# Kernel optimization log

Hardware: AMD Instinct MI355X
Metric: run time of the kernel (lower is better)

Reference implementation:

```python
"""Hybrid streaming-encoder trunk.

DEPTH layers, each: RMSNorm -> one combined input projection whose columns are split among four
parallel token mixers (A: chunk-band attention with clipped relative-position bias, B: multi-head latent
attention with decoupled rotary key, C: forgetting attention, D: Conformer convolution module) ->
per-branch projection to D_MODEL -> per-channel sigmoid-gated sum -> output projection -> residual;
then RMSNorm -> squared-ReLU MLP -> residual. A final RMSNorm closes the trunk.

Inputs: x (BATCH, SEQ, D_MODEL) float32, positions (BATCH, SEQ) int32 (absolute stream positions, used
by the rotary key of mixer B), per-layer parameters stacked on a leading DEPTH axis.
Output: (BATCH, SEQ, D_MODEL).
"""
import jax, jax.numpy as jnp
from jax import lax
import numpy as np

D_MODEL = 1024
BATCH = 4
SEQ = 4096
DEPTH = 2

CHUNK = 64
Q_BLOCK = 128
HEAD_DIM = 64
NORM_EPS = 1e-6

A_HEADS = 4
A_W = A_HEADS * HEAD_DIM
A_LEFT_CHUNKS = 8
A_MAX_REL = 128

B_HEADS = 4
B_Q_LORA = 256
B_KV_LORA = 128
B_NOPE = 64
B_ROPE = 32
B_V = 64
ROPE_THETA = 10000.0

C_HEADS = 4
C_W = C_HEADS * HEAD_DIM
FORGET_BIAS_MEAN = 3.0

CONV_CH = 256
CONV_K = 31

N_BRANCH = 4
BRANCH_W = 256
D_FF = 4 * D_MODEL

IN_SPLITS = (A_W, A_W, A_W,
             B_Q_LORA, B_KV_LORA, B_ROPE,
             C_W, C_W, C_W, C_HEADS,
             CONV_CH, CONV_CH)
IN_COLS = sum(IN_SPLITS)


def _normal(key, shape, scale):
    return scale * jax.random.normal(key, shape, jnp.float32)


def rms_norm(x, g):
    xf = x.astype(jnp.float32)
    y = xf * lax.rsqrt(jnp.mean(xf * xf, axis=-1, keepdims=True) + NORM_EPS)
    return (y * g.astype(jnp.float32)).astype(x.dtype)


def layer_norm(x, g, b):
    xf = x.astype(jnp.float32)
    mu = jnp.mean(xf, axis=-1, keepdims=True)
    xc = xf - mu
    var = jnp.mean(xc * xc, axis=-1, keepdims=True)
    y = xc * lax.rsqrt(var + NORM_EPS) * g.astype(jnp.float32) + b.astype(jnp.float32)
    return y.astype(x.dtype)


def apply_rope(x, positions):
    half = x.shape[-1] // 2
    inv_freq = 1.0 / (ROPE_THETA ** (jnp.arange(half, dtype=jnp.float32) / half))
    ang = positions.astype(jnp.float32)[..., None] * inv_freq
    if x.ndim == 4:
        ang = ang[:, :, None, :]
    cos, sin = jnp.cos(ang), jnp.sin(ang)
    xf = x.astype(jnp.float32)
    x1, x2 = xf[..., :half], xf[..., half:]
    return jnp.concatenate([x1 * cos - x2 * sin, x2 * cos + x1 * sin], axis=-1).astype(x.dtype)


def chunk_band_attention(q, k, v, rel_table):
    """Each chunk of CHUNK queries attends to its own chunk and the A_LEFT_CHUNKS previous chunks.
    q, k, v: (B, S, H, D); rel_table: (H, 2*A_MAX_REL+1). Returns (B, S, H, D)."""
    b, s, h, d = q.shape
    nc = s // CHUNK
    w = A_LEFT_CHUNKS + 1
    qc = q.reshape(b, nc, CHUNK, h, d)

    def band(t):
        tc = t.reshape(b, nc, CHUNK, h, t.shape[-1])
        tp = jnp.pad(tc, ((0, 0), (A_LEFT_CHUNKS, 0), (0, 0), (0, 0), (0, 0)))
        return jnp.concatenate([tp[:, j:j + nc] for j in range(w)], axis=2)

    kb, vb = band(k), band(v)
    key_chunk = jnp.arange(nc)[:, None] + jnp.arange(w)[None, :] - A_LEFT_CHUNKS
    valid = jnp.repeat(key_chunk >= 0, CHUNK, axis=1)
    rel = (jnp.arange(CHUNK)[:, None] + A_LEFT_CHUNKS * CHUNK) - jnp.arange(w * CHUNK)[None, :]
    rel_idx = jnp.clip(rel, -A_MAX_REL, A_MAX_REL) + A_MAX_REL
    bias = rel_table[:, rel_idx].astype(jnp.float32)
    scores = jnp.einsum('bcqhd,bckhd->bchqk', qc, kb).astype(jnp.float32) * (d ** -0.5)
    scores = scores + bias[None, None]
    scores = jnp.where(valid[None, :, None, None, :], scores, -jnp.inf)
    p = jax.nn.softmax(scores, axis=-1).astype(v.dtype)
    out = jnp.einsum('bchqk,bckhd->bcqhd', p, vb)
    return out.reshape(b, s, h, -1)


def block_causal_attention(q, k, v, causal_unit, log_forget_cum=None):
    """Dense softmax attention swept in Q_BLOCK query blocks. Key s is visible to query t iff
    s // causal_unit <= t // causal_unit (causal_unit=CHUNK: chunk-causal, 1: per-frame causal).
    If log_forget_cum (B, S, H) is given, logits get F[t] - F[s] = sum_{s<j<=t} log f_j.
    q, k: (B, S, H, Dk); v: (B, S, H, Dv). Returns (B, S, H, Dv)."""
    b, s, h, dk = q.shape
    nb = s // Q_BLOCK
    scale = dk ** -0.5
    key_unit = jnp.arange(s) // causal_unit
    qb = q.reshape(b, nb, Q_BLOCK, h, dk).swapaxes(0, 1)
    starts = jnp.arange(nb) * Q_BLOCK

    def attend(q_blk, start, f_blk):
        sc = jnp.einsum('bqhd,bkhd->bhqk', q_blk, k).astype(jnp.float32) * scale
        if f_blk is not None:
            f_k = log_forget_cum.transpose(0, 2, 1)[:, :, None, :]
            sc = sc + f_blk.transpose(0, 2, 1)[..., None] - f_k
        q_unit = (start + jnp.arange(Q_BLOCK)) // causal_unit
        mask = key_unit[None, :] <= q_unit[:, None]
        sc = jnp.where(mask[None, None], sc, -jnp.inf)
        p = jax.nn.softmax(sc, axis=-1).astype(v.dtype)
        return jnp.einsum('bhqk,bkhd->bqhd', p, v)

    if log_forget_cum is None:
        out = lax.map(lambda xs: attend(xs[0], xs[1], None), (qb, starts))
    else:
        fb = log_forget_cum.reshape(b, nb, Q_BLOCK, h).swapaxes(0, 1)
        out = lax.map(lambda xs: attend(xs[0], xs[1], xs[2]), (qb, starts, fb))
    return out.swapaxes(0, 1).reshape(b, s, h, -1)


def hybrid_layer(x, positions, g_mix, w_in, w_gate, b_gate, rel_bias, g_q_lat, w_uq, g_kv_lat, w_ukv,
                 b_forget, w_dw, b_dw, g_conv_ln, b_conv_ln, w_branch, w_o, g_ffn, w_up, w_down):
    b, s, _ = x.shape
    h = rms_norm(x, g_mix)
    split_points = [int(i) for i in np.cumsum(IN_SPLITS)[:-1]]
    (a_q, a_k, a_v, b_qlat, b_kvlat, b_krope,
     c_q, c_k, c_v, c_f, d_val, d_gate) = jnp.split(h @ w_in, split_points, axis=-1)

    def heads(t, n):
        return t.reshape(b, s, n, -1)

    out_a = chunk_band_attention(heads(a_q, A_HEADS), heads(a_k, A_HEADS), heads(a_v, A_HEADS), rel_bias)

    q = (rms_norm(b_qlat, g_q_lat) @ w_uq).reshape(b, s, B_HEADS, B_NOPE + B_ROPE)
    q = jnp.concatenate([q[..., :B_NOPE], apply_rope(q[..., B_NOPE:], positions)], axis=-1)
    kv = (rms_norm(b_kvlat, g_kv_lat) @ w_ukv).reshape(b, s, B_HEADS, B_NOPE + B_V)
    k_rot = apply_rope(b_krope, positions)
    k = jnp.concatenate([kv[..., :B_NOPE],
                         jnp.broadcast_to(k_rot[:, :, None, :], (b, s, B_HEADS, B_ROPE))], axis=-1)
    out_b = block_causal_attention(q, k, kv[..., B_NOPE:], CHUNK)

    log_f = jax.nn.log_sigmoid(c_f.astype(jnp.float32) + b_forget.astype(jnp.float32))
    f_cum = jnp.cumsum(log_f, axis=1)
    out_c = block_causal_attention(heads(c_q, C_HEADS), heads(c_k, C_HEADS), heads(c_v, C_HEADS), 1, f_cum)

    u = d_val * jax.nn.sigmoid(d_gate)
    u = lax.conv_general_dilated(u, w_dw[:, None, :], window_strides=(1,), padding=[(CONV_K - 1, 0)],
                                 dimension_numbers=('NWC', 'WIO', 'NWC'),
                                 feature_group_count=CONV_CH) + b_dw
    out_d = jax.nn.silu(layer_norm(u, g_conv_ln, b_conv_ln))

    branches = jnp.stack([out_a.reshape(b, s, BRANCH_W), out_b.reshape(b, s, BRANCH_W),
                          out_c.reshape(b, s, BRANCH_W), out_d], axis=2)
    proj = jnp.einsum('bsnc,ncd->bsnd', branches, w_branch)
    gates = jax.nn.sigmoid(h @ w_gate + b_gate).reshape(b, s, N_BRANCH, D_MODEL)
    x = x + jnp.sum(gates * proj, axis=2) @ w_o

    hf = rms_norm(x, g_ffn)
    x = x + jnp.square(jax.nn.relu(hf @ w_up)) @ w_down
    return x


def setup_inputs(seed: int = 0) -> dict:
    key = jax.random.key(seed)
    ks = jax.random.split(key, 24)
    L = DEPTH
    x = _normal(ks[0], (BATCH, SEQ, D_MODEL), 1.0)
    offset = jax.random.randint(ks[1], (BATCH, 1), 0, 4 * SEQ, dtype=jnp.int32)
    positions = offset + jnp.arange(SEQ, dtype=jnp.int32)[None, :]
    return dict(
        x=x,
        positions=positions,
        g_mix=1.0 + _normal(ks[2], (L, D_MODEL), 0.05),
        w_in=_normal(ks[3], (L, D_MODEL, IN_COLS), D_MODEL ** -0.5),
        w_gate=_normal(ks[4], (L, D_MODEL, N_BRANCH * D_MODEL), D_MODEL ** -0.5),
        b_gate=_normal(ks[5], (L, N_BRANCH * D_MODEL), 0.02),
        rel_bias=_normal(ks[6], (L, A_HEADS, 2 * A_MAX_REL + 1), 0.2),
        g_q_lat=1.0 + _normal(ks[7], (L, B_Q_LORA), 0.05),
        w_uq=_normal(ks[8], (L, B_Q_LORA, B_HEADS * (B_NOPE + B_ROPE)), B_Q_LORA ** -0.5),
        g_kv_lat=1.0 + _normal(ks[9], (L, B_KV_LORA), 0.05),
        w_ukv=_normal(ks[10], (L, B_KV_LORA, B_HEADS * (B_NOPE + B_V)), B_KV_LORA ** -0.5),
        b_forget=FORGET_BIAS_MEAN + _normal(ks[11], (L, C_HEADS), 0.5),
        w_dw=_normal(ks[12], (L, CONV_K, CONV_CH), CONV_K ** -0.5),
        b_dw=_normal(ks[13], (L, CONV_CH), 0.02),
        g_conv_ln=1.0 + _normal(ks[14], (L, CONV_CH), 0.05),
        b_conv_ln=_normal(ks[15], (L, CONV_CH), 0.02),
        w_branch=_normal(ks[16], (L, N_BRANCH, BRANCH_W, D_MODEL), BRANCH_W ** -0.5),
        w_o=_normal(ks[17], (L, D_MODEL, D_MODEL), D_MODEL ** -0.5),
        g_ffn=1.0 + _normal(ks[18], (L, D_MODEL), 0.05),
        w_up=_normal(ks[19], (L, D_MODEL, D_FF), D_MODEL ** -0.5),
        w_down=_normal(ks[20], (L, D_FF, D_MODEL), D_FF ** -0.5),
        g_final=1.0 + _normal(ks[21], (D_MODEL,), 0.05),
    )


def reference(x, positions, g_mix, w_in, w_gate, b_gate, rel_bias, g_q_lat, w_uq, g_kv_lat, w_ukv,
              b_forget, w_dw, b_dw, g_conv_ln, b_conv_ln, w_branch, w_o, g_ffn, w_up, w_down, g_final):
    for l in range(DEPTH):
        x = hybrid_layer(x, positions, g_mix[l], w_in[l], w_gate[l], b_gate[l], rel_bias[l],
                         g_q_lat[l], w_uq[l], g_kv_lat[l], w_ukv[l], b_forget[l], w_dw[l], b_dw[l],
                         g_conv_ln[l], b_conv_ln[l], w_branch[l], w_o[l], g_ffn[l], w_up[l], w_down[l])
    return rms_norm(x, g_final)
```

## Files before the change

### kernel.hip

```cpp
#include <hip/hip_runtime.h>
#include <hip/hip_cooperative_groups.h>
#include <cstdio>
#include <cstdint>
namespace cg = cooperative_groups;

#define LAS __attribute__((address_space(3)))
typedef unsigned short bf16_t;
typedef short bf16x8 __attribute__((ext_vector_type(8)));
typedef short s16x4 __attribute__((ext_vector_type(4)));
typedef float f32x4 __attribute__((ext_vector_type(4)));
typedef float f32x16 __attribute__((ext_vector_type(16)));
typedef unsigned u32x4 __attribute__((ext_vector_type(4)));
typedef unsigned u32x2 __attribute__((ext_vector_type(2)));
typedef float f32x2_t __attribute__((ext_vector_type(2)));
typedef __bf16 bf16x2_t __attribute__((ext_vector_type(2)));

constexpr int NB = 4, SEQ = 4096, DM = 1024, TOK = NB * SEQ, DFF = 4096, INC = 2468, PLD = 2560;
constexpr int C_AQ = 0, C_AK = 256, C_AV = 512, C_BQL = 768, C_BKVL = 1024, C_BKR = 1152, C_CQ = 1184, C_CK = 1440, C_CV = 1696, C_CF = 1952, C_DV = 1956, C_DG = 2212;
constexpr float LOG2E = 1.4426950408889634f;
constexpr float EPS = 1e-6f;
constexpr size_t MiB = 1u << 20;
constexpr size_t WS_W1T = 4 * MiB, WS_W2T = 12 * MiB, WS_XN = 20 * MiB, WS_PROJ = 52 * MiB, WS_XA = 52 * MiB, WS_H = 116 * MiB;
constexpr size_t WS_QKVB = 132 * MiB, WS_MIXED = 132 * MiB, WS_BR = 164 * MiB, WS_LAT = 196 * MiB, WS_U = 208 * MiB;
constexpr size_t WS_WINT = 216 * MiB, WS_WGT = 221 * MiB, WS_WLT = 229 * MiB, WS_WBT = 230 * MiB, WS_WOT = 238 * MiB;
constexpr size_t WS_CTL = 244 * MiB, WS_FCUM = 244 * MiB + 256 * 1024, WS_KROT = 245 * MiB, WS_END = 256 * MiB;
constexpr size_t WS_WINT1 = 251 * MiB, WS_WLT1 = 0;
constexpr size_t WS_ROWSS = 246 * MiB, ROWSS_STRIDE = (size_t)TOK * 16;
constexpr int LDS_RINV = 131072 + 1024 + 16384;
constexpr int LDS_BYTES = LDS_RINV + 1024;

struct Args {
    const float* x; const int* pos; const float* g_mix; const float* w_in; const float* w_gate; const float* b_gate; const float* rel_bias;
    const float* g_q_lat; const float* w_uq; const float* g_kv_lat; const float* w_ukv; const float* b_forget; const float* w_dw; const float* b_dw;
    const float* g_conv_ln; const float* b_conv_ln; const float* w_branch; const float* w_o; const float* g_ffn; const float* w_up; const float* w_down; const float* g_final;
    float* out; unsigned char* ws;
};

typedef const __attribute__((address_space(4))) Args* cargs_t;
__device__ __forceinline__ cargs_t get_args() { cargs_t p = (cargs_t)__builtin_amdgcn_kernarg_segment_ptr(); asm volatile("" : "+s"(p)); return p; }
__device__ __forceinline__ int fresh_tid() { int t = threadIdx.x; asm volatile("" : "+v"(t)); return t; }
__device__ __forceinline__ float bf2f(unsigned short b) { return __uint_as_float((unsigned)b << 16); }
__device__ __forceinline__ unsigned pk2(float lo, float hi) { f32x2_t v = {lo, hi}; bf16x2_t b = __builtin_convertvector(v, bf16x2_t); return __builtin_bit_cast(unsigned, b); }
__device__ __forceinline__ float lo_f(unsigned w) { return __uint_as_float(w << 16); }
__device__ __forceinline__ float hi_f(unsigned w) { return __uint_as_float(w & 0xffff0000u); }
__device__ __forceinline__ float wave_sum(float v) {
#pragma unroll
    for (int o = 1; o < 64; o <<= 1) v += __shfl_xor(v, o);
    return v;
}
__device__ __forceinline__ float sigmoidf_(float x) { return 1.0f / (1.0f + __expf(-x)); }
#define LDS_WAIT() asm volatile("s_waitcnt lgkmcnt(0)" ::: "memory")
__device__ __forceinline__ float row_rinv(const float* slots, int row, int fq) {
    const f32x4 a = *(const f32x4*)(slots + (size_t)row * 16 + 4 * fq);
    float s = (a.x + a.y) + (a.z + a.w);
    s += __shfl_xor(s, 16); s += __shfl_xor(s, 32);
    return __builtin_amdgcn_rsqf(s * (1.0f / 1024.0f) + EPS);
}
__device__ __forceinline__ void fill_rinv_table(LAS unsigned char* lds, const float* slots, int pm) {
    const int t = fresh_tid();
// ... 5 lines not shown
__device__ __forceinline__ float lds_rinv_read(unsigned addr) { float r; asm volatile("ds_read_b32 %0, %1" : "=v"(r) : "v"(addr)); return r; }
namespace pg8 {
constexpr int BM = 256, BK = 64, HALF = 128, HTB = HALF * BK * 2, STAGE_BYTES = 8 * HTB, NXCD = 8, WGM = 8;
__host__ __device__ __forceinline__ int lds_byte(int r, int c) { const int st = (r >> 4) * 2 + (c >> 5), rr = r & 15, cc = c & 31, ob = rr * 64 + cc * 2; return st * 1024 + (ob ^ (((ob >> 9) & 1) << 5)); }
__host__ __device__ __forceinline__ void stage_rc(int b, int& R, int& C) { const int st = b / 1024, sb = b % 1024, swz = sb ^ (((sb >> 9) & 1) << 5); R = (st >> 1) * 16 + swz / 64; C = (st & 1) * 32 + (swz % 64) / 2; }
__host__ __device__ __forceinline__ int perm32(int rho) { const int n = rho >> 4, i = rho & 15; return 8 * (i >> 2) + 4 * n + (i & 3); }

struct Unit { int pm, pn, nt, kind; const char* a; const char* b; };

__device__ __forceinline__ bool tile_of(int L, int nM, int nN, int& pm, int& pn) {
    const int nwg = nM * nN; if (L >= nwg) return false;
    int wgid = L; { const int q = nwg / NXCD, r = nwg % NXCD, xcd = wgid % NXCD, off = wgid / NXCD; wgid = (xcd < r ? xcd * (q + 1) : r * (q + 1) + (xcd - r) * q) + off; }
    const int nig = WGM * nN, gid = wgid / nig, fm = gid * WGM, gsz = (nM - fm) < WGM ? (nM - fm) : WGM;
    pm = fm + ((wgid % nig) % gsz); pn = (wgid % nig) / gsz; return true;
}
struct PlainOrder {
    const char* A; const char* Bt; int lda, ldb, nM, nN, nt, G, c;
    __device__ __forceinline__ bool next(int i, Unit& u) const {
        int pm, pn; if (!tile_of(i * G + c, nM, nN, pm, pn)) return false;
        u.pm = pm; u.pn = pn; u.nt = nt; u.kind = 0; u.a = A + (size_t)pm * 256 * lda * 2; u.b = Bt + (size_t)pn * 256 * ldb * 2; return true;
    }
};
struct GateBranchOrder {
    const char* XN; const char* BR; const char* WgT; const char* WbT; int G, c;
    __device__ __forceinline__ bool next(int i, Unit& u) const {
        const int gi = i >> 3, j = i & 7; int pm, pd; if (!tile_of(gi * G + c, 64, 4, pm, pd)) return false;
        const int n = j >> 1, kind = j & 1; u.pm = pm; u.pn = n * 4 + pd; u.kind = kind;
        if (kind == 0) { u.nt = 16; u.a = XN + (size_t)pm * 256 * 1024 * 2; u.b = WgT + (size_t)u.pn * 256 * 1024 * 2; }
        else { u.nt = 4; u.a = BR + ((size_t)pm * 256 * 1024 + n * 256) * 2; u.b = WbT + ((size_t)u.pn * 256 * 1024 + n * 256) * 2; }
        return true;
    }
};

template <int ACT  , bool RS  > struct EpiBf16 {
    static constexpr bool PERM = true; struct State {};
    bf16_t* O; int ldc; const float* rowss; int pm_tab; unsigned tab;
    __device__ __forceinline__ void operator()(const f32x4 (&acc)[2][2][4][2], State&, const Unit& u, int wr, int wc, int fr, int fq) const {
        asm volatile("" : "+v"(fr), "+v"(fq));
        const int row0 = u.pm * BM + wr * 64 + fr, col0 = u.pn * BM + wc * 32 + 8 * fq;
        float rv[2][4];
        if (RS) {
            if (u.pm == pm_tab) {
#pragma unroll
                for (int ai = 0; ai < 2; ++ai)
#pragma unroll
                    for (int m = 0; m < 4; ++m) rv[ai][m] = lds_rinv_read(tab + (unsigned)(wr * 64 + fr + ai * HALF + m * 16) * 4u);
                asm volatile("s_waitcnt lgkmcnt(0)" : "+v"(rv[0][0]), "+v"(rv[0][1]), "+v"(rv[0][2]), "+v"(rv[0][3]), "+v"(rv[1][0]), "+v"(rv[1][1]), "+v"(rv[1][2]), "+v"(rv[1][3]));
            } else {
#pragma unroll
                for (int ai = 0; ai < 2; ++ai)
#pragma unroll
                    for (int m = 0; m < 4; ++m) rv[ai][m] = row_rinv(rowss, row0 + ai * HALF + m * 16, fq);
            }
        }
#pragma unroll
        for (int ai = 0; ai < 2; ++ai)
#pragma unroll
            for (int m = 0; m < 4; ++m) { bf16_t* rowp = O + (size_t)(row0 + ai * HALF + m * 16) * ldc + col0;
                float rinv = 1.f; if (RS) rinv = rv[ai][m];
#pragma unroll
                for (int bj = 0; bj < 2; ++bj) { f32x4 v0 = acc[ai][bj][m][0], v1 = acc[ai][bj][m][1];
                    if (RS) { v0 = v0 * rinv; v1 = v1 * rinv; }
                    if (ACT == 2) {
#pragma unroll
                        for (int e = 0; e < 4; ++e) { const float a0 = fmaxf(v0[e], 0.f), a1 = fmaxf(v1[e], 0.f); v0[e] = a0 * a0; v1[e] = a1 * a1; } }
                    u32x4 w; w.x = pk2(v0[0], v0[1]); w.y = pk2(v0[2], v0[3]); w.z = pk2(v1[0], v1[1]); w.w = pk2(v1[2], v1[3]);
                    *(u32x4*)(rowp + bj * HALF) = w; } }
    }
};
template <bool BASEF32> struct EpiRes {
    static constexpr bool PERM = true; struct State {};
    const void* base; bf16_t* out; float* rowss;
    __device__ __forceinline__ void operator()(const f32x4 (&acc)[2][2][4][2], State&, const Unit& u, int wr, int wc, int fr, int fq) const {
        asm volatile("" : "+v"(fr), "+v"(fq));
        const int row0 = u.pm * BM + wr * 64 + fr, col0 = u.pn * BM + wc * 32 + 8 * fq;
#pragma unroll
        for (int ai = 0; ai < 2; ++ai) {
            f32x4 bs[4][2][2];
#pragma unroll
            for (int m = 0; m < 4; ++m) { const size_t off = (size_t)(row0 + ai * HALF + m * 16) * 1024 + col0;
#pragma unroll
                for (int bj = 0; bj < 2; ++bj) {
                    if (BASEF32) { bs[m][bj][0] = *(const f32x4*)((const float*)base + off + bj * HALF); bs[m][bj][1] = *(const f32x4*)((const float*)base + off + bj * HALF + 4); }
                    else { const u32x4 w = *(const u32x4*)((const bf16_t*)base + off + bj * HALF);
                        bs[m][bj][0] = (f32x4){lo_f(w.x), hi_f(w.x), lo_f(w.y), hi_f(w.y)}; bs[m][bj][1] = (f32x4){lo_f(w.z), hi_f(w.z), lo_f(w.w), hi_f(w.w)}; } } }
            asm volatile("" ::: "memory");
#pragma unroll
            for (int m = 0; m < 4; ++m) { const int row = row0 + ai * HALF + m * 16; const size_t off = (size_t)row * 1024 + col0; float ss = 0.f;
#pragma unroll
                for (int bj = 0; bj < 2; ++bj) { const f32x4 v0 = bs[m][bj][0] + acc[ai][bj][m][0], v1 = bs[m][bj][1] + acc[ai][bj][m][1];
                    u32x4 w; w.x = pk2(v0[0], v0[1]); w.y = pk2(v0[2], v0[3]); w.z = pk2(v1[0], v1[1]); w.w = pk2(v1[2], v1[3]); *(u32x4*)(out + off + bj * HALF) = w;
                    ss += ((v0.x * v0.x + v0.y * v0.y) + (v0.z * v0.z + v0.w * v0.w)) + ((v1.x * v1.x + v1.y * v1.y) + (v1.z * v1.z + v1.w * v1.w)); }
                ss += __shfl_xor(ss, 16); ss += __shfl_xor(ss, 32); if (fq == 0) rowss[(size_t)row * 16 + u.pn * 4 + wc] = ss; }
            asm volatile("" ::: "memory");
        }
    }
};
struct EpiGateBranch {
    static constexpr bool PERM = true;
    struct State { unsigned g8[2][2][4][2]; };
// ... 126 lines not shown
#undef PG8_LDA
#undef PG8_LDB
#undef PG8_MMA
#undef PG8_WAIT_V
#undef PG8_WAIT_L
#undef PG8_BAR
#undef PG8_SCHED
}
}

namespace att {
constexpr int VP = 144;
typedef short v4i16_t __attribute__((ext_vector_type(4)));
__device__ __forceinline__ int crow(int i, int h) { return (i & 3) + 8 * (i >> 2) + 4 * h; }
__device__ __forceinline__ s16x4 vtr(const LAS unsigned char* p) { return __builtin_bit_cast(s16x4, __builtin_amdgcn_ds_read_tr16_b64_v4i16((LAS v4i16_t*)p)); }
#define MFMA32(a, b, c) __builtin_amdgcn_mfma_f32_32x32x16_bf16((a), (b), (c), 0, 0, 0)

template <int MODE>
__device__ __forceinline__ void unit(int layer, int b, int h, int qb, LAS unsigned char* lds) {
    const cargs_t ap = get_args();
    unsigned char* const ws_ = ap->ws;
    constexpr int DK = MODE == 1 ? 96 : 64, ND = DK / 16, KP = DK * 2 + 16, KBUF = 64 * KP, VBUF = 64 * VP;
    LAS unsigned char* Ks = lds; LAS unsigned char* Vs = lds + 2 * KBUF;
    LAS float* Fs = (LAS float*)(lds + 2 * KBUF + 2 * VBUF); LAS float* Tab = Fs + 128;
    const int tid = fresh_tid(), lane = tid & 63, wid = __builtin_amdgcn_readfirstlane(tid >> 6), r = lane & 31, hh = lane >> 5;
    const size_t tok0 = (size_t)b * SEQ;
    const int qw = qb * 256 + wid * 32, qc = qw >> 6;
    const bf16_t* PROJ = (const bf16_t*)(ws_ + WS_PROJ); const bf16_t* QKVB = (const bf16_t*)(ws_ + WS_QKVB); const bf16_t* KROT = (const bf16_t*)(ws_ + WS_KROT);
    const float* FCUM = (const float*)(ws_ + WS_FCUM) + (size_t)(b * 4 + h) * SEQ;
    bf16_t* BR = (bf16_t*)(ws_ + WS_BR);
    const bf16_t *Qp, *Kp, *Vp; int ldq, ldk;
    if (MODE == 0) { Qp = PROJ + C_AQ + h * 64; Kp = PROJ + C_AK + h * 64; Vp = PROJ + C_AV + h * 64; ldq = PLD; ldk = PLD; }
    else if (MODE == 2) { Qp = PROJ + C_CQ + h * 64; Kp = PROJ + C_CK + h * 64; Vp = PROJ + C_CV + h * 64; ldq = PLD; ldk = PLD; }
    else { Qp = QKVB + h * 96; Kp = QKVB + 384 + h * 128; Vp = Kp + 64; ldq = 1024; ldk = 1024; }
    const int t_lo = (MODE == 0) ? (qb * 4 - 8 > 0 ? qb * 4 - 8 : 0) : 0, t_hi = qb * 4 + 4;
    const float cs = (MODE == 1 ? 0.10206207261596577f : 0.125f) * LOG2E;

    u32x4 kregA, vregA, kr2A, kregB, vregB, kr2B; float fregA = 0.f, fregB = 0.f;
    const int srow = tid >> 3, sch = tid & 7;
#define ATT_LOAD(j, X) do { const size_t trow = tok0 + (size_t)(j) * 64; \
        kreg##X = *(const u32x4*)(Kp + (trow + srow) * ldk + sch * 8); vreg##X = *(const u32x4*)(Vp + (trow + srow) * ldk + sch * 8); \
        if (MODE == 1) { if (tid < 256) kr2##X = *(const u32x4*)(KROT + (trow + (tid >> 2)) * 32 + (tid & 3) * 8); } \
        if (MODE == 2) { if (tid < 64) freg##X = FCUM[(j) * 64 + tid]; } } while (0)
#define ATT_STORE(s, X) do { *(LAS u32x4*)(Ks + (s) * KBUF + srow * KP + sch * 16) = kreg##X; *(LAS u32x4*)(Vs + (s) * VBUF + srow * VP + sch * 16) = vreg##X; \
        if (MODE == 1) { if (tid < 256) *(LAS u32x4*)(Ks + (s) * KBUF + (tid >> 2) * KP + 128 + (tid & 3) * 16) = kr2##X; } \
        if (MODE == 2) { if (tid < 64) Fs[(s) * 64 + tid] = freg##X * LOG2E; } } while (0)

    ATT_LOAD(t_hi - 1, A);
    ATT_LOAD(t_hi - 2, B);
    if (MODE == 0) { if (tid < 257) Tab[tid] = ap->rel_bias[(size_t)(layer * 4 + h) * 257 + tid] * LOG2E; }
    bf16x8 qf[ND];
    { const bf16_t* qrow = Qp + (tok0 + qw + r) * ldq;
#pragma unroll
      for (int d0 = 0; d0 < ND; ++d0) qf[d0] = *(const bf16x8*)(qrow + d0 * 16 + hh * 8); }
    if (MODE == 1) {
        const float pos = (float)ap->pos[tok0 + qw + r];
#pragma unroll
        for (int j = 0; j < 8; ++j) {
            const float invf = exp2f(-(float)(8 * hh + j) * 0.8304820237218406f);
            const float ang = pos * invf, kk = rintf(ang * 0.15915494309189535f);
            float rem = fmaf(-kk, 6.2831854820251465f, ang); rem = fmaf(kk, 1.7484555e-7f, rem);
            const float sn = __sinf(rem), cn = __cosf(rem);
            const float x1 = bf2f((unsigned short)qf[4][j]), x2 = bf2f((unsigned short)qf[5][j]);
            const unsigned w = pk2(x1 * cn - x2 * sn, x2 * cn + x1 * sn);
            qf[4][j] = (short)(w & 0xffffu); qf[5][j] = (short)(w >> 16);
        }
    }
// ... 146 lines not shown
    const bf16_t* U = (const bf16_t*)(ws + WS_U); bf16_t* BR = (bf16_t*)(ws + WS_BR);
    const float* wdw = ap->w_dw + (size_t)l * 31 * 256; const f32x4 bdw = *(const f32x4*)(ap->b_dw + l * 256 + 4 * lane);
    const f32x4 gln = *(const f32x4*)(ap->g_conv_ln + l * 256 + 4 * lane), bln = *(const f32x4*)(ap->b_conv_ln + l * 256 + 4 * lane);
    const int ts0 = t0 & (SEQ - 1);
    const float* wl = wdw + 4 * lane; asm volatile("" : "+v"(wl));
    u32x2 ur[38];
#pragma unroll
    for (int i = 0; i < 38; ++i) { const int tt = ts0 - 30 + i; ur[i] = (u32x2){0u, 0u}; if (tt >= 0) ur[i] = *(const u32x2*)(U + (size_t)(t0 - 30 + i) * 256 + 4 * lane); }
    f32x4 acc[8];
#pragma unroll
    for (int j = 0; j < 8; ++j) acc[j] = bdw;
#pragma unroll
    for (int k = 0; k < 31; ++k) { const f32x4 w = *(const f32x4*)(wl + k * 256);
#pragma unroll
        for (int j = 0; j < 8; ++j) { const u32x2 u = ur[j + k];
            acc[j].x = fmaf(lo_f(u.x), w.x, acc[j].x); acc[j].y = fmaf(hi_f(u.x), w.y, acc[j].y); acc[j].z = fmaf(lo_f(u.y), w.z, acc[j].z); acc[j].w = fmaf(hi_f(u.y), w.w, acc[j].w); } }
#pragma unroll
    for (int j = 0; j < 8; ++j) {
        const float mean = wave_sum((acc[j].x + acc[j].y) + (acc[j].z + acc[j].w)) * (1.0f / 256.0f);
        const f32x4 d = acc[j] - mean;
        const float rstd = 1.0f / sqrtf(wave_sum((d.x * d.x + d.y * d.y) + (d.z * d.z + d.w * d.w)) * (1.0f / 256.0f) + EPS);
        const f32x4 y = d * rstd * gln + bln;
        u32x2 o; o.x = pk2(y.x * sigmoidf_(y.x), y.y * sigmoidf_(y.y)); o.y = pk2(y.z * sigmoidf_(y.z), y.w * sigmoidf_(y.w));
        *(u32x2*)(BR + (size_t)(t0 + j) * 1024 + 768 + 4 * lane) = o;
    }
}

__device__ __forceinline__ void win_item(int l, int r, LAS float* scr, int lane) {
    const cargs_t ap = get_args();
    transpose_item(ap->w_in + (size_t)l * 1024 * INC, INC, 80, (bf16_t*)(ap->ws + (l == 0 ? WS_WINT : WS_WINT1)), 1024, scr, r, lane, ap->g_mix + l * 1024);
}
__device__ __forceinline__ void wlat_chunk(int l, int c) {
    const cargs_t ap = get_args();
    const float* w_uq = ap->w_uq + (size_t)l * 256 * 384; const float* w_ukv = ap->w_ukv + (size_t)l * 128 * 512;
    const int n = c / 48, k0 = (c % 48) * 8; float v[8];
#pragma unroll
    for (int e = 0; e < 8; ++e) { const int k = k0 + e; v[e] = (n < 384 && k < 256) ? w_uq[(size_t)k * 384 + n] : ((n >= 384 && n < 896 && k >= 256) ? w_ukv[(size_t)(k - 256) * 512 + (n - 384)] : 0.f); }
    u32x4 o; o.x = pk2(v[0], v[1]); o.y = pk2(v[2], v[3]); o.z = pk2(v[4], v[5]); o.w = pk2(v[6], v[7]);
    *(u32x4*)((bf16_t*)(ap->ws + (l == 0 ? WS_WLT : WS_WLT1)) + (size_t)n * 384 + k0) = o;
}

#define XB_TMO      128
#define XB_XCNT(j)  (256  + 64 * (j))
#define XB_XSUB(j)  (1280 + 64 * (j))
#define XB_XGEN(j)  (2304 + 64 * (j))
#define XB_TOP      3328
#define XB_TOPGEN   3392
#define XCD_BAR_WORDS 3456
#define XB_SPIN_CAP (1u << 18)
__device__ __forceinline__ unsigned xb_ld(unsigned* p)              { return __hip_atomic_load(p, __ATOMIC_RELAXED, __HIP_MEMORY_SCOPE_AGENT); }
__device__ __forceinline__ unsigned xb_add(unsigned* p, unsigned v) { return __hip_atomic_fetch_add(p, v, __ATOMIC_RELAXED, __HIP_MEMORY_SCOPE_AGENT); }
__device__ __forceinline__ unsigned xb_xcc_id() { return (unsigned)__builtin_amdgcn_s_getreg((3 << 11) | 20) & 0xFu; }
#define XB_SPIN(cond, bar) do { unsigned _sp = 0; while (cond) { __builtin_amdgcn_s_sleep(1); \
    if ((++_sp & 255u) == 0u) { if (xb_ld(&(bar)[XB_TMO])) break; if (_sp > XB_SPIN_CAP) { atomicAdd(&(bar)[XB_TMO], 1u); break; } } } } while (0)
struct XcdBarrier { unsigned* bar; unsigned x; volatile LAS unsigned* st; };
__device__ __forceinline__ void xcd_barrier_complete(unsigned* bar, unsigned x, unsigned& nloc, unsigned& nx) {
    const unsigned G = gridDim.x * gridDim.y * gridDim.z;
    unsigned sum, cnt, mine, sp = 0u;
    for (;;) {
        sum = 0u; cnt = 0u; mine = 0u;
#pragma unroll
        for (unsigned j = 0; j < 16; ++j) { const unsigned c = xb_ld(&bar[XB_XCNT(j)]); sum += c; cnt += (c > 0u) ? 1u : 0u; mine = (j == x) ? c : mine; }
        if (sum == G) break;
        __builtin_amdgcn_s_sleep(1);
        if ((++sp & 255u) == 0u) { if (xb_ld(&bar[XB_TMO])) break; if (sp > XB_SPIN_CAP) { atomicAdd(&bar[XB_TMO], 1u); break; } }
    }
    nloc = mine > 0u ? mine : 1u; nx = cnt > 0u ? cnt : 1u;
}
__device__ __forceinline__ void xcd_barrier(const XcdBarrier& b) {
    asm volatile("s_waitcnt vmcnt(0)" ::: "memory");
// ... 42 lines not shown
#define REP_SYNC 0
#define PHASE_BEGIN(R) _Pragma("unroll 1") for (int rep = 0; rep < (R); ++rep) {
#define PHASE_END GRID_BAR(); }
__global__ void __launch_bounds__(512, 2) fwd_megakernel(Args A_unused) {
    extern __shared__ __attribute__((aligned(16))) unsigned char lds_raw[];
    LAS unsigned char* lds = (LAS unsigned char*)lds_raw;
    {
        if (threadIdx.x < 8) ((LAS unsigned*)(lds + LDS_MISC))[threadIdx.x] = 0u;
        __syncthreads();
        const cargs_t ap = get_args();
        if (threadIdx.x == 0) (void)xb_add((unsigned*)(ap->ws + WS_CTL) + CTL_BAR_WORD + XB_XCNT(xb_xcc_id()), 1u);
    }
    cg::this_grid().sync();

#pragma unroll 1
    for (int l = 0; l < 2; ++l) {
        if (l == 0) {
        PHASE_BEGIN(REP_P1)
            const cargs_t ap = get_args(); unsigned char* const ws = ap->ws;
            const int tid = fresh_tid(), lane = tid & 63, wid = __builtin_amdgcn_readfirstlane(tid >> 6), G = gridDim.x, bx = blockIdx.x, gw = bx * 8 + wid, NGW = G * 8;
            LAS float* scr = (LAS float*)(lds + wid * 16384);
            for (int it = gw; it < 1280; it += NGW) win_item(0, it, scr, lane);
            for (int c = bx * 512 + tid; c < 1024 * 48; c += G * 512) wlat_chunk(0, c);
            const float* xin = ap->x; bf16_t* XN = WSP(bf16_t, WS_XN); float* rss = WSP(float, WS_ROWSS);
            for (int m = gw; m < TOK; m += NGW) prenorm_row(xin + (size_t)m * 1024, XN + (size_t)m * 1024, rss + (size_t)m * 16, lane);
        GRID_BAR(); }
        }
        PHASE_BEGIN(REP_P2)
            const cargs_t ap = get_args(); unsigned char* const ws = ap->ws;
            const char* hin = (l == 0) ? WSP(const char, WS_XN) : (const char*)ap->out;
            pg8::PlainOrder S{hin, (l == 0) ? WSP(const char, WS_WINT) : WSP(const char, WS_WINT1), 1024, 1024, 64, 10, 16, (int)gridDim.x, (int)blockIdx.x};
            const float* slots = WSP(const float, WS_ROWSS) + (size_t)(l * 2) * ROWSS_STRIDE;
            pg8::Unit u0; int pm0 = -1; if (S.next(0, u0)) { pm0 = u0.pm; fill_rinv_table(lds, slots, pm0); }
            pg8::EpiBf16<0, true> E{WSP(bf16_t, WS_PROJ), PLD, slots, pm0, (unsigned)(uintptr_t)(lds + LDS_RINV)};
            pg8::gemm_phase(lds, 1024, 1024, S, E);
        PHASE_END
        PHASE_BEGIN(REP_P3)
            const cargs_t ap = get_args(); unsigned char* const ws = ap->ws;
            const int tid = fresh_tid(), lane = tid & 63, wid = __builtin_amdgcn_readfirstlane(tid >> 6), G = gridDim.x, bx = blockIdx.x, gw = bx * 8 + wid, NGW = G * 8;
            const bf16_t* PROJ = WSP(const bf16_t, WS_PROJ);
            if (bx < 16) {
                const int b = bx >> 2, h = bx & 3; const float bf = ap->b_forget[l * 4 + h];
                const bf16_t* src = PROJ + ((size_t)b * SEQ + tid * 8) * PLD + C_CF + h;
                float v[8];
#pragma unroll
                for (int i = 0; i < 8; ++i) v[i] = bf2f(src[(size_t)i * PLD]);
#pragma unroll
                for (int i = 0; i < 8; ++i) { v[i] = logsig(v[i] + bf); if (i) v[i] += v[i - 1]; }
                float incl = v[7];
#pragma unroll
                for (int o = 1; o < 64; o <<= 1) { const float u = __shfl_up(incl, o); if (lane >= o) incl += u; }
                LAS float* wtot = (LAS float*)(lds + 131072 + 64);
                if (lane == 63) wtot[wid] = incl;
                __syncthreads();
                float off = incl - v[7];
                for (int w = 0; w < wid; ++w) off += wtot[w];
                float* dst = WSP(float, WS_FCUM) + (size_t)(b * 4 + h) * SEQ + tid * 8;
                f32x4 o0 = {v[0] + off, v[1] + off, v[2] + off, v[3] + off}, o1 = {v[4] + off, v[5] + off, v[6] + off, v[7] + off};
                *(f32x4*)dst = o0; *(f32x4*)(dst + 4) = o1;
            }
            const float* gq = ap->g_q_lat + l * 256; const float* gkv = ap->g_kv_lat + l * 128; const int* posp = ap->pos;
            bf16_t* LAT = WSP(bf16_t, WS_LAT); bf16_t* KROT = WSP(bf16_t, WS_KROT); bf16_t* U = WSP(bf16_t, WS_U);
            const f32x4 ggq = *(const f32x4*)(gq + 4 * lane); const float gk0 = gkv[2 * lane], gk1 = gkv[2 * lane + 1];
            const float invf = exp2f(-(float)(lane & 15) * 0.8304820237218406f);
            for (int t0 = gw * 4; t0 < TOK; t0 += NGW * 4) {
                u32x2 wq4[4], dv4[4], dg4[4]; unsigned wkv4[4]; float x14[4], x24[4], pos4[4];
#pragma unroll
                for (int j = 0; j < 4; ++j) { const bf16_t* row = PROJ + (size_t)(t0 + j) * PLD;
                    wq4[j] = *(const u32x2*)(row + C_BQL + 4 * lane); wkv4[j] = *(const unsigned*)(row + C_BKVL + 2 * lane);
                    dv4[j] = *(const u32x2*)(row + C_DV + 4 * lane); dg4[j] = *(const u32x2*)(row + C_DG + 4 * lane);
                    x14[j] = bf2f(row[C_BKR + (lane & 15)]); x24[j] = bf2f(row[C_BKR + 16 + (lane & 15)]); pos4[j] = (float)posp[t0 + j]; }
#pragma unroll
                for (int j = 0; j < 4; ++j) { const int t = t0 + j;
                    {
                        const u32x2 w = wq4[j]; const float a0 = lo_f(w.x), a1 = hi_f(w.x), a2 = lo_f(w.y), a3 = hi_f(w.y);
                        const float rinv = 1.0f / sqrtf(wave_sum(a0 * a0 + a1 * a1 + a2 * a2 + a3 * a3) * (1.0f / 256.0f) + EPS);
                        u32x2 o; o.x = pk2(a0 * rinv * ggq.x, a1 * rinv * ggq.y); o.y = pk2(a2 * rinv * ggq.z, a3 * rinv * ggq.w);
                        *(u32x2*)(LAT + (size_t)t * 384 + 4 * lane) = o;
                    }
                    {
                        const unsigned w = wkv4[j]; const float a0 = lo_f(w), a1 = hi_f(w);
                        const float rinv = 1.0f / sqrtf(wave_sum(a0 * a0 + a1 * a1) * (1.0f / 128.0f) + EPS);
                        *(unsigned*)(LAT + (size_t)t * 384 + 256 + 2 * lane) = pk2(a0 * rinv * gk0, a1 * rinv * gk1);
                    }
                    if (lane < 16) {
                        const float ang = pos4[j] * invf, kk = rintf(ang * 0.15915494309189535f);
                        float rem = fmaf(-kk, 6.2831854820251465f, ang); rem = fmaf(kk, 1.7484555e-7f, rem);
                        const float sn = __sinf(rem), cn = __cosf(rem);
                        const unsigned w = pk2(x14[j] * cn - x24[j] * sn, x24[j] * cn + x14[j] * sn);
                        KROT[(size_t)t * 32 + lane] = (bf16_t)(w & 0xffffu); KROT[(size_t)t * 32 + 16 + lane] = (bf16_t)(w >> 16);
                    }
                    {
                        const u32x2 v = dv4[j], gt = dg4[j];
                        u32x2 o; o.x = pk2(lo_f(v.x) * sigmoidf_(lo_f(gt.x)), hi_f(v.x) * sigmoidf_(hi_f(gt.x))); o.y = pk2(lo_f(v.y) * sigmoidf_(lo_f(gt.y)), hi_f(v.y) * sigmoidf_(hi_f(gt.y)));
                        *(u32x2*)(U + (size_t)t * 256 + 4 * lane) = o;
                    }
                }
            }
        PHASE_END
        PHASE_BEGIN(REP_P4)
            { const cargs_t ap = get_args(); unsigned char* const ws = ap->ws;
              pg8::PlainOrder S{WSP(const char, WS_LAT), (l == 0) ? WSP(const char, WS_WLT) : WSP(const char, WS_WLT1), 384, 384, 64, 4, 6, (int)gridDim.x, (int)blockIdx.x};
              pg8::EpiBf16<0, false> E{WSP(bf16_t, WS_QKVB), 1024, nullptr, -1, 0u};
              pg8::gemm_phase(lds, 384, 384, S, E); }
        PHASE_END
        PHASE_BEGIN(REP_P5)
            LAS int* wq = (LAS int*)(lds + 131072);
            for (;;) {
                __syncthreads();
                if (threadIdx.x == 0) { const cargs_t ap = get_args(); wq[0] = atomicAdd((int*)(ap->ws + WS_CTL) + 16 * (l * 8 + rep), 1); }
                __syncthreads();
                const int it = wq[0];
                if (it >= 768 + 256 + N_LATE_ITEMS / 16 + (l == 0 ? 80 + 96 : 0)) break;
                if (it >= 768) {
                    const int tidq = fresh_tid(), laneq = tidq & 63, widq = __builtin_amdgcn_readfirstlane(tidq >> 6);
                    if (it < 1024) conv_tokens(l, ((it - 768) * 8 + widq) * 8, laneq);
                    else if (it >= 1024 + N_LATE_ITEMS / 16) {
                        const int e = it - (1024 + N_LATE_ITEMS / 16);
                        if (e < 80) { LAS float* scr = (LAS float*)(lds + widq * 16384); win_item(l + 1, e * 16 + widq * 2, scr, laneq); win_item(l + 1, e * 16 + widq * 2 + 1, scr, laneq); }
                        else wlat_chunk(l + 1, (e - 80) * 512 + tidq);
                    }
                    else { LAS float* scr = (LAS float*)(lds + widq * 16384); const int r0 = (it - 1024) * 16 + widq * 2; late_weight_item(l, r0, scr, laneq); late_weight_item(l, r0 + 1, scr, laneq); }
                    continue;
                }
                int mode, bh, qb;
                if (it >= 384 && it < 640) { const int a = it - 384; mode = 0; bh = a & 15; qb = a >> 4; }
                else { const int k = it < 384 ? it : it - 256; const int lvl = k >> 5, w = k & 31; qb = 15 - lvl; mode = (w < 16) ? 1 : 2; bh = w & 15; }
                if (mode == 0) att::unit<0>(l, bh >> 2, bh & 3, qb, lds);
                else if (mode == 1) att::unit<1>(l, bh >> 2, bh & 3, qb, lds);
                else att::unit<2>(l, bh >> 2, bh & 3, qb, lds);
            }
        PHASE_END
        PHASE_BEGIN(REP_P6)
            const cargs_t ap = get_args(); unsigned char* const ws = ap->ws;
            const char* hin = (l == 0) ? WSP(const char, WS_XN) : (const char*)ap->out;
            pg8::GateBranchOrder S{hin, WSP(const char, WS_BR), WSP(const char, WS_WGT), WSP(const char, WS_WBT), (int)gridDim.x, (int)blockIdx.x};
            pg8::EpiGateBranch E{WSP(bf16_t, WS_MIXED), ap->b_gate + (size_t)l * 4096, WSP(const float, WS_ROWSS) + (size_t)(l * 2) * ROWSS_STRIDE, (LAS unsigned*)(lds + 131072 + 1024)};
            pg8::gemm_phase(lds, 1024, 1024, S, E);
        PHASE_END
        PHASE_BEGIN(REP_P7)
            const cargs_t ap = get_args(); unsigned char* const ws = ap->ws;
            pg8::PlainOrder S{WSP(const char, WS_MIXED), WSP(const char, WS_WOT), 1024, 1024, 64, 4, 16, (int)gridDim.x, (int)blockIdx.x};
            if (l == 0) { pg8::EpiRes<true> E{ap->x, WSP(bf16_t, WS_XA), WSP(float, WS_ROWSS) + (size_t)1 * ROWSS_STRIDE};
                pg8::gemm_phase(lds, 1024, 1024, S, E); }
            else { pg8::EpiRes<false> E{ap->out, WSP(bf16_t, WS_XA), WSP(float, WS_ROWSS) + (size_t)3 * ROWSS_STRIDE};
                pg8::gemm_phase(lds, 1024, 1024, S, E); }
        PHASE_END
        PHASE_BEGIN(REP_P9)
            const cargs_t ap = get_args(); unsigned char* const ws = ap->ws;
            pg8::PlainOrder S{WSP(const char, WS_XA), WSP(const char, WS_W1T), 1024, 1024, 64, 16, 16, (int)gridDim.x, (int)blockIdx.x};
            const float* slots = WSP(const float, WS_ROWSS) + (size_t)(l * 2 + 1) * ROWSS_STRIDE;
            pg8::Unit u0; int pm0 = -1; if (S.next(0, u0)) { pm0 = u0.pm; fill_rinv_table(lds, slots, pm0); }
            pg8::EpiBf16<2, true> E{WSP(bf16_t, WS_H), 4096, slots, pm0, (unsigned)(uintptr_t)(lds + LDS_RINV)};
            pg8::gemm_phase(lds, 1024, 1024, S, E);
        PHASE_END
        PHASE_BEGIN(REP_P10)
            const cargs_t ap = get_args(); unsigned char* const ws = ap->ws;
            pg8::PlainOrder S{WSP(const char, WS_H), WSP(const char, WS_W2T), 4096, 4096, 64, 4, 64, (int)gridDim.x, (int)blockIdx.x};
            if (l == 0) { pg8::EpiRes<false> E{WSP(const bf16_t, WS_XA), (bf16_t*)ap->out, WSP(float, WS_ROWSS) + (size_t)2 * ROWSS_STRIDE};
                pg8::gemm_phase(lds, 4096, 4096, S, E); }
            else { pg8::EpiRes<false> E{WSP(const bf16_t, WS_XA), WSP(bf16_t, WS_XN), WSP(float, WS_ROWSS) + (size_t)4 * ROWSS_STRIDE};
                pg8::gemm_phase(lds, 4096, 4096, S, E); }
        PHASE_END
    }
    _Pragma("unroll 1") for (int i = 0; i < REP_SYNC; ++i) GRID_BAR();
    {
        const cargs_t ap = get_args(); unsigned char* const ws = ap->ws;
        const int tid = fresh_tid(), lane = tid & 63, wid = __builtin_amdgcn_readfirstlane(tid >> 6), gw = blockIdx.x * 8 + wid, NGW = gridDim.x * 8;
        float* out = ap->out; const bf16_t* YF = WSP(const bf16_t, WS_XN); const f32x4* gf = (const f32x4*)ap->g_final + lane; const float* rss = WSP(const float, WS_ROWSS) + (size_t)4 * ROWSS_STRIDE;
        for (int m = gw; m < TOK; m += NGW) {
            const float rinv = __builtin_amdgcn_rsqf(wave_sum(lane < 16 ? rss[(size_t)m * 16 + lane] : 0.f) * (1.0f / 1024.0f) + EPS);
            const u32x2* yr = (const u32x2*)(YF + (size_t)m * 1024) + lane; f32x4* orow = (f32x4*)(out + (size_t)m * 1024) + lane;
            u32x2 w[4];
#pragma unroll
            for (int j = 0; j < 4; ++j) w[j] = yr[64 * j];
#pragma unroll
            for (int j = 0; j < 4; ++j) { const f32x4 g4 = gf[64 * j]; orow[64 * j] = (f32x4){lo_f(w[j].x) * rinv * g4.x, hi_f(w[j].x) * rinv * g4.y, lo_f(w[j].y) * rinv * g4.z, hi_f(w[j].y) * rinv * g4.w}; }
        }
    }
}

extern "C" void kernel_launch(void* const* d_in, const int* in_sizes, int n_in, void* d_out, int out_size, void* d_ws, size_t ws_size, hipStream_t stream) {
    static int grid = 0;
    if (grid == 0) {
        if (n_in != 22 || out_size != TOK * DM || ws_size < WS_END) { fprintf(stderr, "kernel_launch: unexpected shapes (n_in %d out %d ws %zu)\n", n_in, out_size, ws_size); grid = -1; return; }
        int dev = 0, cus = 0, per_cu = 0;
// ... 18 lines not shown
```

Before: 1.585 ms.

## Fuse MLA latent RMSNorm into input-projection epilogue and up-projection GEMM

The input-projection GEMM epilogue now accumulates per-row sum-of-squares for the q-latent and kv-latent column ranges into a small workspace buffer. The latent up-projection GEMM reads those sums and applies the RMS scale in its epilogue, and the norm gains are folded into the prepacked up-projection weights. This removes the separate pass that normalized and rewrote the latent activations, along with one grid-wide phase barrier. The up-projection now reads directly from the strided projection buffer, and the K/V column offsets within QKVB are shifted to match the new weight layout.

```diff
diff --git a/kernel.hip b/kernel.hip
--- a/kernel.hip
+++ b/kernel.hip
@@ -24,7 +24,7 @@
 constexpr size_t WS_QKVB = 132 * MiB, WS_MIXED = 132 * MiB, WS_BR = 164 * MiB, WS_LAT = 196 * MiB, WS_U = 208 * MiB;
 constexpr size_t WS_WINT = 216 * MiB, WS_WGT = 221 * MiB, WS_WLT = 229 * MiB, WS_WBT = 230 * MiB, WS_WOT = 238 * MiB;
 constexpr size_t WS_CTL = 244 * MiB, WS_FCUM = 244 * MiB + 256 * 1024, WS_KROT = 245 * MiB, WS_END = 256 * MiB;
-constexpr size_t WS_WINT1 = 251 * MiB, WS_WLT1 = 0;
+constexpr size_t WS_WINT1 = 251 * MiB, WS_WLT1 = 0, WS_LATSS = 1 * MiB;
 constexpr size_t WS_ROWSS = 246 * MiB, ROWSS_STRIDE = (size_t)TOK * 16;
 constexpr int LDS_RINV = 131072 + 1024 + 16384;
 constexpr int LDS_BYTES = LDS_RINV + 1024;
@@ -96,14 +96,14 @@
     }
 };
 
-template <int ACT  , bool RS  > struct EpiBf16 {
+template <int ACT  , int RS  , bool LATSS = false  > struct EpiBf16 {
     static constexpr bool PERM = true; struct State {};
-    bf16_t* O; int ldc; const float* rowss; int pm_tab; unsigned tab;
+    bf16_t* O; int ldc; const float* rowss; int pm_tab; unsigned tab; float* latss;
     __device__ __forceinline__ void operator()(const f32x4 (&acc)[2][2][4][2], State&, const Unit& u, int wr, int wc, int fr, int fq) const {
         asm volatile("" : "+v"(fr), "+v"(fq));
         const int row0 = u.pm * BM + wr * 64 + fr, col0 = u.pn * BM + wc * 32 + 8 * fq;
         float rv[2][4];
-        if (RS) {
+        if (RS == 1) {
             if (u.pm == pm_tab) {
 #pragma unroll
                 for (int ai = 0; ai < 2; ++ai)
@@ -121,15 +121,21 @@
         for (int ai = 0; ai < 2; ++ai)
 #pragma unroll
             for (int m = 0; m < 4; ++m) { bf16_t* rowp = O + (size_t)(row0 + ai * HALF + m * 16) * ldc + col0;
-                float rinv = 1.f; if (RS) rinv = rv[ai][m];
+                float rinv = 1.f; if (RS == 1) rinv = rv[ai][m];
+                if (RS == 2) { const f32x4 a = *(const f32x4*)(latss + (size_t)(row0 + ai * HALF + m * 16) * 8 + (u.pn >= 2 ? 4 : 0));
+                    rinv = __builtin_amdgcn_rsqf(((a.x + a.y) + (a.z + a.w)) * (u.pn >= 2 ? (1.0f / 128.0f) : (1.0f / 256.0f)) + EPS); }
+                float lss = 0.f;
 #pragma unroll
                 for (int bj = 0; bj < 2; ++bj) { f32x4 v0 = acc[ai][bj][m][0], v1 = acc[ai][bj][m][1];
                     if (RS) { v0 = v0 * rinv; v1 = v1 * rinv; }
+                    if (LATSS) { if (bj == 0 || u.pn == 3) lss += ((v0.x * v0.x + v0.y * v0.y) + (v0.z * v0.z + v0.w * v0.w)) + ((v1.x * v1.x + v1.y * v1.y) + (v1.z * v1.z + v1.w * v1.w)); }
                     if (ACT == 2) {
 #pragma unroll
                         for (int e = 0; e < 4; ++e) { const float a0 = fmaxf(v0[e], 0.f), a1 = fmaxf(v1[e], 0.f); v0[e] = a0 * a0; v1[e] = a1 * a1; } }
                     u32x4 w; w.x = pk2(v0[0], v0[1]); w.y = pk2(v0[2], v0[3]); w.z = pk2(v1[0], v1[1]); w.w = pk2(v1[2], v1[3]);
-                    *(u32x4*)(rowp + bj * HALF) = w; } }
+                    *(u32x4*)(rowp + bj * HALF) = w; }
+                if (LATSS) { if (u.pn == 3 || u.pn == 4) { lss += __shfl_xor(lss, 16); lss += __shfl_xor(lss, 32);
+                    if (fq == 0) latss[(size_t)(row0 + ai * HALF + m * 16) * 8 + (u.pn == 4 ? 4 : 0) + wc] = lss; } } }
     }
 };
 template <bool BASEF32> struct EpiRes {
@@ -322,7 +328,7 @@
     const bf16_t *Qp, *Kp, *Vp; int ldq, ldk;
     if (MODE == 0) { Qp = PROJ + C_AQ + h * 64; Kp = PROJ + C_AK + h * 64; Vp = PROJ + C_AV + h * 64; ldq = PLD; ldk = PLD; }
     else if (MODE == 2) { Qp = PROJ + C_CQ + h * 64; Kp = PROJ + C_CK + h * 64; Vp = PROJ + C_CV + h * 64; ldq = PLD; ldk = PLD; }
-    else { Qp = QKVB + h * 96; Kp = QKVB + 384 + h * 128; Vp = Kp + 64; ldq = 1024; ldk = 1024; }
+    else { Qp = QKVB + h * 96; Kp = QKVB + 512 + h * 128; Vp = Kp + 64; ldq = 1024; ldk = 1024; }
     const int t_lo = (MODE == 0) ? (qb * 4 - 8 > 0 ? qb * 4 - 8 : 0) : 0, t_hi = qb * 4 + 4;
     const float cs = (MODE == 1 ? 0.10206207261596577f : 0.125f) * LOG2E;
 
@@ -535,10 +541,10 @@
 }
 __device__ __forceinline__ void wlat_chunk(int l, int c) {
     const cargs_t ap = get_args();
-    const float* w_uq = ap->w_uq + (size_t)l * 256 * 384; const float* w_ukv = ap->w_ukv + (size_t)l * 128 * 512;
+    const float* w_uq = ap->w_uq + (size_t)l * 256 * 384; const float* w_ukv = ap->w_ukv + (size_t)l * 128 * 512; const float* gq = ap->g_q_lat + l * 256; const float* gkv = ap->g_kv_lat + l * 128;
     const int n = c / 48, k0 = (c % 48) * 8; float v[8];
 #pragma unroll
-    for (int e = 0; e < 8; ++e) { const int k = k0 + e; v[e] = (n < 384 && k < 256) ? w_uq[(size_t)k * 384 + n] : ((n >= 384 && n < 896 && k >= 256) ? w_ukv[(size_t)(k - 256) * 512 + (n - 384)] : 0.f); }
+    for (int e = 0; e < 8; ++e) { const int k = k0 + e; v[e] = (n < 384 && k < 256) ? gq[k] * w_uq[(size_t)k * 384 + n] : ((n >= 512 && k >= 256) ? gkv[k - 256] * w_ukv[(size_t)(k - 256) * 512 + (n - 512)] : 0.f); }
     u32x4 o; o.x = pk2(v[0], v[1]); o.y = pk2(v[2], v[3]); o.z = pk2(v[4], v[5]); o.w = pk2(v[6], v[7]);
     *(u32x4*)((bf16_t*)(ap->ws + (l == 0 ? WS_WLT : WS_WLT1)) + (size_t)n * 384 + k0) = o;
 }
@@ -647,7 +653,7 @@
             pg8::PlainOrder S{hin, (l == 0) ? WSP(const char, WS_WINT) : WSP(const char, WS_WINT1), 1024, 1024, 64, 10, 16, (int)gridDim.x, (int)blockIdx.x};
             const float* slots = WSP(const float, WS_ROWSS) + (size_t)(l * 2) * ROWSS_STRIDE;
             pg8::Unit u0; int pm0 = -1; if (S.next(0, u0)) { pm0 = u0.pm; fill_rinv_table(lds, slots, pm0); }
-            pg8::EpiBf16<0, true> E{WSP(bf16_t, WS_PROJ), PLD, slots, pm0, (unsigned)(uintptr_t)(lds + LDS_RINV)};
+            pg8::EpiBf16<0, 1, true> E{WSP(bf16_t, WS_PROJ), PLD, slots, pm0, (unsigned)(uintptr_t)(lds + LDS_RINV), WSP(float, WS_LATSS)};
             pg8::gemm_phase(lds, 1024, 1024, S, E);
         PHASE_END
         PHASE_BEGIN(REP_P3)
@@ -674,30 +680,17 @@
                 f32x4 o0 = {v[0] + off, v[1] + off, v[2] + off, v[3] + off}, o1 = {v[4] + off, v[5] + off, v[6] + off, v[7] + off};
                 *(f32x4*)dst = o0; *(f32x4*)(dst + 4) = o1;
             }
-            const float* gq = ap->g_q_lat + l * 256; const float* gkv = ap->g_kv_lat + l * 128; const int* posp = ap->pos;
-            bf16_t* LAT = WSP(bf16_t, WS_LAT); bf16_t* KROT = WSP(bf16_t, WS_KROT); bf16_t* U = WSP(bf16_t, WS_U);
-            const f32x4 ggq = *(const f32x4*)(gq + 4 * lane); const float gk0 = gkv[2 * lane], gk1 = gkv[2 * lane + 1];
+            const int* posp = ap->pos;
+            bf16_t* KROT = WSP(bf16_t, WS_KROT); bf16_t* U = WSP(bf16_t, WS_U);
             const float invf = exp2f(-(float)(lane & 15) * 0.8304820237218406f);
             for (int t0 = gw * 4; t0 < TOK; t0 += NGW * 4) {
-                u32x2 wq4[4], dv4[4], dg4[4]; unsigned wkv4[4]; float x14[4], x24[4], pos4[4];
+                u32x2 dv4[4], dg4[4]; float x14[4], x24[4], pos4[4];
 #pragma unroll
                 for (int j = 0; j < 4; ++j) { const bf16_t* row = PROJ + (size_t)(t0 + j) * PLD;
-                    wq4[j] = *(const u32x2*)(row + C_BQL + 4 * lane); wkv4[j] = *(const unsigned*)(row + C_BKVL + 2 * lane);
                     dv4[j] = *(const u32x2*)(row + C_DV + 4 * lane); dg4[j] = *(const u32x2*)(row + C_DG + 4 * lane);
                     x14[j] = bf2f(row[C_BKR + (lane & 15)]); x24[j] = bf2f(row[C_BKR + 16 + (lane & 15)]); pos4[j] = (float)posp[t0 + j]; }
 #pragma unroll
                 for (int j = 0; j < 4; ++j) { const int t = t0 + j;
-                    {
-                        const u32x2 w = wq4[j]; const float a0 = lo_f(w.x), a1 = hi_f(w.x), a2 = lo_f(w.y), a3 = hi_f(w.y);
-                        const float rinv = 1.0f / sqrtf(wave_sum(a0 * a0 + a1 * a1 + a2 * a2 + a3 * a3) * (1.0f / 256.0f) + EPS);
-                        u32x2 o; o.x = pk2(a0 * rinv * ggq.x, a1 * rinv * ggq.y); o.y = pk2(a2 * rinv * ggq.z, a3 * rinv * ggq.w);
-                        *(u32x2*)(LAT + (size_t)t * 384 + 4 * lane) = o;
-                    }
-                    {
-                        const unsigned w = wkv4[j]; const float a0 = lo_f(w), a1 = hi_f(w);
-                        const float rinv = 1.0f / sqrtf(wave_sum(a0 * a0 + a1 * a1) * (1.0f / 128.0f) + EPS);
-                        *(unsigned*)(LAT + (size_t)t * 384 + 256 + 2 * lane) = pk2(a0 * rinv * gk0, a1 * rinv * gk1);
-                    }
                     if (lane < 16) {
                         const float ang = pos4[j] * invf, kk = rintf(ang * 0.15915494309189535f);
                         float rem = fmaf(-kk, 6.2831854820251465f, ang); rem = fmaf(kk, 1.7484555e-7f, rem);
@@ -712,12 +705,10 @@
                     }
                 }
             }
-        PHASE_END
-        PHASE_BEGIN(REP_P4)
-            { const cargs_t ap = get_args(); unsigned char* const ws = ap->ws;
-              pg8::PlainOrder S{WSP(const char, WS_LAT), (l == 0) ? WSP(const char, WS_WLT) : WSP(const char, WS_WLT1), 384, 384, 64, 4, 6, (int)gridDim.x, (int)blockIdx.x};
-              pg8::EpiBf16<0, false> E{WSP(bf16_t, WS_QKVB), 1024, nullptr, -1, 0u};
-              pg8::gemm_phase(lds, 384, 384, S, E); }
+            { const cargs_t ap2 = get_args(); unsigned char* const ws = ap2->ws;
+              pg8::PlainOrder S{WSP(const char, WS_PROJ) + C_BQL * 2, (l == 0) ? WSP(const char, WS_WLT) : WSP(const char, WS_WLT1), PLD, 384, 64, 4, 6, (int)gridDim.x, (int)blockIdx.x};
+              pg8::EpiBf16<0, 2> E{WSP(bf16_t, WS_QKVB), 1024, nullptr, -1, 0u, WSP(float, WS_LATSS)};
+              pg8::gemm_phase(lds, PLD, 384, S, E); }
         PHASE_END
         PHASE_BEGIN(REP_P5)
             LAS int* wq = (LAS int*)(lds + 131072);
@@ -766,7 +757,7 @@
             pg8::PlainOrder S{WSP(const char, WS_XA), WSP(const char, WS_W1T), 1024, 1024, 64, 16, 16, (int)gridDim.x, (int)blockIdx.x};
             const float* slots = WSP(const float, WS_ROWSS) + (size_t)(l * 2 + 1) * ROWSS_STRIDE;
             pg8::Unit u0; int pm0 = -1; if (S.next(0, u0)) { pm0 = u0.pm; fill_rinv_table(lds, slots, pm0); }
-            pg8::EpiBf16<2, true> E{WSP(bf16_t, WS_H), 4096, slots, pm0, (unsigned)(uintptr_t)(lds + LDS_RINV)};
+            pg8::EpiBf16<2, 1> E{WSP(bf16_t, WS_H), 4096, slots, pm0, (unsigned)(uintptr_t)(lds + LDS_RINV), nullptr};
             pg8::gemm_phase(lds, 1024, 1024, S, E);
         PHASE_END
         PHASE_BEGIN(REP_P10)
```

Result: no change. 1.559 ms (-1.6%).
